# Performance work log

Hardware: AMD Instinct MI355X
Metric: run time of the kernel (lower is better)

The kernel has to match this reference:

```python
"""Hybrid parallel-head-group decoder layer (Hymba-style integration).

One trunk layer: pre-RMSNorm -> one combined input projection whose columns are
partitioned among three head groups that read the same normalised input:
  A) MoBA block-sparse causal attention (8 heads x 128, blocks of 256 keys,
     per-query top-3 fully-past blocks chosen by q . mean(k) plus own block),
  B) multi-scale causal pooling mixer (4 channel groups x 128, trailing windows
     2/4/8/16, mean minus token, per-group linear map, per-channel scale),
  C) cross-attention into 256 memory tokens (4 heads x 128).
Each branch is gated by SiLU(gate) of its own width (Mamba-style widening),
outputs are concatenated over head groups and sent through one output
projection, added to the residual stream; final RMSNorm. NoPE throughout.

Inputs:  x (BATCH, SEQ, D_MODEL), mem (BATCH, 256, D_MODEL), per-layer weights.
Output:  (BATCH, SEQ, D_MODEL).
"""
import jax, jax.numpy as jnp
from jax import lax
import numpy as np

D_MODEL = 2048
BATCH = 2
SEQ = 8192
DEPTH = 1

MEM_LEN = 256
HEAD_DIM = 128
D_MIX = D_MODEL
N_MOBA_HEADS = D_MIX // 2 // HEAD_DIM
MOBA_WIDTH = N_MOBA_HEADS * HEAD_DIM
N_MEM_HEADS = 4
MEM_WIDTH = N_MEM_HEADS * HEAD_DIM
POOL_WIDTH = D_MIX - MOBA_WIDTH - MEM_WIDTH
POOL_WINDOWS = (2, 4, 8, 16)
N_POOL_GROUPS = len(POOL_WINDOWS)
POOL_GROUP_DIM = POOL_WIDTH // N_POOL_GROUPS
MOBA_BLOCK = 256
MOBA_TOPK = 3
QUERY_CHUNK = 32
EPS = 1e-6
IN_SIZES = (MOBA_WIDTH, MOBA_WIDTH, MOBA_WIDTH, MOBA_WIDTH,
            POOL_WIDTH, POOL_WIDTH,
            MEM_WIDTH, MEM_WIDTH)
D_IN = sum(IN_SIZES)
IN_OFFSETS = [int(o) for o in np.cumsum(IN_SIZES)[:-1]]


def rmsnorm(x, g):
    xf = x.astype(jnp.float32)
    y = xf * lax.rsqrt(jnp.mean(xf * xf, axis=-1, keepdims=True) + EPS)
    return (y * g.astype(jnp.float32)).astype(x.dtype)


def moba_attention(q, k, v):
    """q, k, v: (B, S, H, Dh) -> (B, S, H, Dh). Causal MoBA with NoPE."""
    B, S, H, Dh = q.shape
    nb = -(-S // MOBA_BLOCK)
    s_pad = nb * MOBA_BLOCK
    pad = ((0, 0), (0, 0), (0, s_pad - S), (0, 0))
    q = jnp.pad(q.transpose(0, 2, 1, 3), pad)
    k = jnp.pad(k.transpose(0, 2, 1, 3), pad)
    v = jnp.pad(v.transpose(0, 2, 1, 3), pad)
    k_blk = k.reshape(B, H, nb, MOBA_BLOCK, Dh)
    v_blk = v.reshape(B, H, nb, MOBA_BLOCK, Dh)
    k_mean = jnp.mean(k_blk.astype(jnp.float32), axis=3)
    n_chunks = s_pad // QUERY_CHUNK
    q_chunks = q.reshape(B, H, n_chunks, QUERY_CHUNK, Dh).transpose(2, 0, 1, 3, 4)
    topk = min(MOBA_TOPK, nb - 1)
    scale = Dh ** -0.5
    b_ix = jnp.arange(B)[:, None, None, None]
    h_ix = jnp.arange(H)[None, :, None, None]
    blk_ids = jnp.arange(nb)

    def chunk(args):
        qc, c = args
        start = c * QUERY_CHUNK
        blk = start // MOBA_BLOCK
        qpos = start + jnp.arange(QUERY_CHUNK)
        kpos = blk * MOBA_BLOCK + jnp.arange(MOBA_BLOCK)
        k_own = lax.dynamic_index_in_dim(k_blk, blk, axis=2, keepdims=False)
        v_own = lax.dynamic_index_in_dim(v_blk, blk, axis=2, keepdims=False)
        s_own = jnp.einsum('bhqd,bhkd->bhqk', qc, k_own).astype(jnp.float32) * scale
        s_own = jnp.where(kpos[None, :] <= qpos[:, None], s_own, -jnp.inf)
        if topk == 0:
            p = jax.nn.softmax(s_own, axis=-1).astype(v.dtype)
            return jnp.einsum('bhqk,bhkd->bhqd', p, v_own)
        gate = jnp.einsum('bhqd,bhnd->bhqn', qc.astype(jnp.float32), k_mean)
        gate = jnp.where(blk_ids < blk, gate, -jnp.inf)
        _, idx = lax.top_k(gate, topk)
        valid = idx < blk
        k_sel = k_blk[b_ix, h_ix, idx]
        v_sel = v_blk[b_ix, h_ix, idx]
        s_sel = jnp.einsum('bhqd,bhqnkd->bhqnk', qc, k_sel).astype(jnp.float32) * scale
        s_sel = jnp.where(valid[..., None], s_sel, -jnp.inf)
        s_sel = s_sel.reshape(B, H, QUERY_CHUNK, topk * MOBA_BLOCK)
        p = jax.nn.softmax(jnp.concatenate([s_sel, s_own], axis=-1), axis=-1).astype(v.dtype)
        p_sel = p[..., :topk * MOBA_BLOCK].reshape(B, H, QUERY_CHUNK, topk, MOBA_BLOCK)
        p_own = p[..., topk * MOBA_BLOCK:]
        return (jnp.einsum('bhqnk,bhqnkd->bhqd', p_sel, v_sel)
                + jnp.einsum('bhqk,bhkd->bhqd', p_own, v_own))

    out = lax.map(chunk, (q_chunks, jnp.arange(n_chunks)))
    out = out.transpose(1, 0, 3, 2, 4).reshape(B, s_pad, H, Dh)
    return out[:, :S]


def multiscale_pool(u, w_pool, pool_scale):
    """u: (B, S, POOL_WIDTH). Causal trailing-window means minus token, per-group linear, per-channel scale."""
    B, S, _ = u.shape
    uf = u.astype(jnp.float32)
    cs = jnp.cumsum(uf, axis=1)
    t = jnp.arange(S)
    outs = []
    for g, w in enumerate(POOL_WINDOWS):
        csg = cs[..., g * POOL_GROUP_DIM:(g + 1) * POOL_GROUP_DIM]
        prev = jnp.pad(csg, ((0, 0), (w, 0), (0, 0)))[:, :S]
        cnt = jnp.minimum(t + 1, w).astype(jnp.float32)[None, :, None]
        outs.append((csg - prev) / cnt)
    pooled = jnp.stack(outs, axis=2) - uf.reshape(B, S, N_POOL_GROUPS, POOL_GROUP_DIM)
    mixed = jnp.einsum('bsgc,gcd->bsgd', pooled.astype(u.dtype), w_pool)
    return mixed.reshape(B, S, POOL_WIDTH) * pool_scale


def memory_attention(q, mem_k, mem_v):
    """q: (B,S,Hm,Dh); mem_k, mem_v: (B,M,Hm,Dh) -> (B,S,Hm,Dh)."""
    s = jnp.einsum('bshd,bmhd->bhsm', q, mem_k).astype(jnp.float32) * (HEAD_DIM ** -0.5)
    p = jax.nn.softmax(s, axis=-1).astype(mem_v.dtype)
    return jnp.einsum('bhsm,bmhd->bshd', p, mem_v)


def hybrid_layer(x, mem, norm_g, mem_norm_g, w_in, w_mem_kv, w_pool, pool_scale, w_out):
    B, S, _ = x.shape
    h = rmsnorm(x, norm_g)
    z = h @ w_in
    q_a, k_a, v_a, g_a, u_p, g_p, q_m, g_m = jnp.split(z, IN_OFFSETS, axis=-1)
    hd = (B, S, N_MOBA_HEADS, HEAD_DIM)
    y_a = moba_attention(q_a.reshape(hd), k_a.reshape(hd), v_a.reshape(hd))
    y_a = y_a.reshape(B, S, MOBA_WIDTH) * jax.nn.silu(g_a)
    y_p = multiscale_pool(u_p, w_pool, pool_scale) * jax.nn.silu(g_p)
    mem_h = rmsnorm(mem, mem_norm_g)
    mk, mv = jnp.split(mem_h @ w_mem_kv, 2, axis=-1)
    M = mem.shape[1]
    y_m = memory_attention(q_m.reshape(B, S, N_MEM_HEADS, HEAD_DIM),
                           mk.reshape(B, M, N_MEM_HEADS, HEAD_DIM),
                           mv.reshape(B, M, N_MEM_HEADS, HEAD_DIM))
    y_m = y_m.reshape(B, S, MEM_WIDTH) * jax.nn.silu(g_m)
    y = jnp.concatenate([y_a, y_p, y_m], axis=-1) @ w_out
    return x + y


def setup_inputs(seed: int = 0) -> dict:
    key = jax.random.key(seed)
    ks = jax.random.split(key, 11)
    f32 = jnp.float32
    x = jax.random.normal(ks[0], (BATCH, SEQ, D_MODEL), f32)
    mem = jax.random.normal(ks[1], (BATCH, MEM_LEN, D_MODEL), f32)
    norm_g = 1.0 + 0.02 * jax.random.normal(ks[2], (DEPTH, D_MODEL), f32)
    mem_norm_g = 1.0 + 0.02 * jax.random.normal(ks[3], (DEPTH, D_MODEL), f32)
    w_in = jax.random.normal(ks[4], (DEPTH, D_MODEL, D_IN), f32) * D_MODEL ** -0.5
    w_mem_kv = jax.random.normal(ks[5], (DEPTH, D_MODEL, 2 * MEM_WIDTH), f32) * D_MODEL ** -0.5
    w_pool = jax.random.normal(ks[6], (DEPTH, N_POOL_GROUPS, POOL_GROUP_DIM, POOL_GROUP_DIM), f32) * POOL_GROUP_DIM ** -0.5
    pool_scale = 1.0 + 0.1 * jax.random.normal(ks[7], (DEPTH, POOL_WIDTH), f32)
    w_out = jax.random.normal(ks[8], (DEPTH, D_MIX, D_MODEL), f32) * D_MIX ** -0.5
    final_norm_g = 1.0 + 0.02 * jax.random.normal(ks[9], (D_MODEL,), f32)
    return {"x": x, "mem": mem, "norm_g": norm_g, "mem_norm_g": mem_norm_g,
            "w_in": w_in, "w_mem_kv": w_mem_kv, "w_pool": w_pool,
            "pool_scale": pool_scale, "w_out": w_out, "final_norm_g": final_norm_g}


def reference(x, mem, norm_g, mem_norm_g, w_in, w_mem_kv, w_pool, pool_scale, w_out, final_norm_g):
    for l in range(DEPTH):
        x = hybrid_layer(x, mem, norm_g[l], mem_norm_g[l], w_in[l], w_mem_kv[l],
                         w_pool[l], pool_scale[l], w_out[l])
    return rmsnorm(x, final_norm_g)
```

## Files before the change

kernel.hip:

```cpp
#include <hip/hip_runtime.h>
#include <hip/hip_cooperative_groups.h>
#include <cstdio>
#include <cstdint>
namespace cg = cooperative_groups;
namespace pg8 {
#define PG8_LAS __attribute__((address_space(3)))
typedef unsigned short bf16_t;
typedef short bf16x8 __attribute__((ext_vector_type(8)));
typedef float f32x4 __attribute__((ext_vector_type(4)));
typedef unsigned u32x4 __attribute__((ext_vector_type(4)));
constexpr int BM = 256, BK = 64, HALF = 128, HTB = HALF * BK * 2  , STAGE_BYTES = 8 * HTB, NXCD = 8, WGM = 8;

__host__ __device__ __forceinline__ int lds_byte(int r, int c) { const int st = (r >> 4) * 2 + (c >> 5), rr = r & 15, cc = c & 31, ob = rr * 64 + cc * 2; return st * 1024 + (ob ^ (((ob >> 9) & 1) << 5)); }
__host__ __device__ __forceinline__ void stage_rc(int b, int& R, int& C) { const int st = b / 1024, sb = b % 1024, swz = sb ^ (((sb >> 9) & 1) << 5); R = (st >> 1) * 16 + swz / 64; C = (st & 1) * 32 + (swz % 64) / 2; }
__host__ __device__ __forceinline__ int perm32(int rho) { const int n = rho >> 4, i = rho & 15; return 8 * (i >> 2) + 4 * n + (i & 3); }

struct Unit { int pm, pn; };
struct Gemm { const bf16_t* A; const bf16_t* Bt; int M, N, K; };

struct StaticOrder {
    int nM, nN, nwg, G, c;
    __host__ __device__ void init(int M, int N, int G_, int c_) { nM = M / BM; nN = N / BM; nwg = nM * nN; G = G_; c = c_; }
    __host__ __device__ bool next(int i, Unit& u) const {
        const long L = (long)i * G + c; if (L >= nwg) return false;
// ... 13 lines not shown
    f32x2 q = t * 0.5307027145f + (-0.7265760135f); q = q * t + 0.7107068705f; q = q * t + (-0.142248368f); q = q * t + 0.127414796f; q = q * t;
    const f32x2 s = (v * v) * (-0.72134752044f);
    f32x2 e; e.x = __builtin_amdgcn_exp2f(s.x); e.y = __builtin_amdgcn_exp2f(s.y);
    const f32x2 m = v * (q * e), r = v - m;
    f32x2 o; o.x = v.x < 0.f ? m.x : r.x; o.y = v.y < 0.f ? m.y : r.y; return o;
}

template <int ACT  > struct EpiBf16 {
    static constexpr bool PERM = true, AFTER_DRAIN = false; static_assert(ACT == 0 || ACT == 1, "EpiBf16: ACT is 0 (none) or 1 (gelu_pk)");
    bf16_t* O; int ldc; const float* bias; int split_cols; size_t split_stride; float scale0;
    __device__ __forceinline__ void operator()(const f32x4 (&acc)[2][2][4][2], const Unit& u, int wr, int wc, int fr, int fq) const {
        const int row0 = u.pm * BM + wr * 64 + fr; int colt = u.pn * BM; bf16_t* base = O;
        float sc = 1.f; if (split_cols) { const int t = colt / split_cols; base += (size_t)t * split_stride; colt -= t * split_cols; if (t == 0) sc = scale0; }
        const int col0 = colt + wc * 32 + 8 * fq, bcol0 = u.pn * BM + wc * 32 + 8 * fq;
        f32x4 bv[2][2];
#pragma unroll
        for (int bj = 0; bj < 2; ++bj)
#pragma unroll
            for (int n = 0; n < 2; ++n) bv[bj][n] = bias ? *(const f32x4*)(bias + bcol0 + bj * HALF + 4 * n) : (f32x4){0.f, 0.f, 0.f, 0.f};
#pragma unroll
        for (int ai = 0; ai < 2; ++ai)
#pragma unroll
            for (int m = 0; m < 4; ++m) { bf16_t* rowp = base + (size_t)(row0 + ai * HALF + m * 16) * ldc + col0;
#pragma unroll
                for (int bj = 0; bj < 2; ++bj) { f32x4 v0 = acc[ai][bj][m][0] + bv[bj][0], v1 = acc[ai][bj][m][1] + bv[bj][1];
                    if (ACT == 1) { f32x2 a = gelu_pk((f32x2){v0[0], v0[1]}), b = gelu_pk((f32x2){v0[2], v0[3]}), c = gelu_pk((f32x2){v1[0], v1[1]}), d = gelu_pk((f32x2){v1[2], v1[3]});
                        v0 = (f32x4){a.x, a.y, b.x, b.y}; v1 = (f32x4){c.x, c.y, d.x, d.y}; }
                    v0 = v0 * sc; v1 = v1 * sc; u32x4 w; w.x = cvt_pk_bf16(v0[0], v0[1]); w.y = cvt_pk_bf16(v0[2], v0[3]); w.z = cvt_pk_bf16(v1[0], v1[1]); w.w = cvt_pk_bf16(v1[2], v1[3]);
                    *(u32x4*)(rowp + bj * HALF) = w; } }
    }
};
template <class Epi, class Sched, bool ALIGN_EPI = false, bool SP2 = false>
__device__ __forceinline__ void gemm_phase(PG8_LAS unsigned char* lds, const Gemm g, const Sched& S, const Epi& E) {
    const int tid = threadIdx.x, wid = __builtin_amdgcn_readfirstlane(tid >> 6), lane = tid & 63, wr = wid >> 2, wc = wid & 3, fr = lane & 15, fq = lane >> 4;
    const int K = g.K, nt = K / BK;
    unsigned voffA[2], voffB[2];
#pragma unroll
    for (int i = 0; i < 2; ++i) { int R, C; stage_rc(tid * 16 + i * 8192, R, C); const int Rb = Epi::PERM ? ((R & ~31) + perm32(R & 31)) : R;
        voffA[i] = (unsigned)(R * K + C) * 2u; voffB[i] = (unsigned)(Rb * K + C) * 2u; }
    const size_t kstep = (size_t)(BK * 2);
    const size_t hstep = (size_t)HALF * K * 2;
    const size_t tstep = 2 * hstep;
    const unsigned ldsw = (unsigned)wid * 1024u;
    const int aoff = lds_byte(wr * 64 + fr, fq * 8), boff = lds_byte(wc * 32 + fr, fq * 8);
#define PG8_SA(b, h) (((b) * 2 + (h)) * HTB)
#define PG8_SB(b, h) ((4 + (b) * 2 + (h)) * HTB)
#define PG8_STAGE(bufoff, gbase, voff) do { _Pragma("unroll") for (int _i = 0; _i < 2; ++_i) \
        __builtin_amdgcn_global_load_lds((const unsigned*)((const char*)(gbase) + (voff)[_i]), (PG8_LAS unsigned*)(lds + (bufoff) + ldsw + _i * 8192), 16, 0, 0); } while (0)
#define PG8_LDA(dst, b, h) do { _Pragma("unroll") for (int m = 0; m < 4; ++m) _Pragma("unroll") for (int k = 0; k < 2; ++k) dst[m][k] = *(const PG8_LAS bf16x8*)(lds + PG8_SA(b, h) + aoff + m * 2048 + k * 1024); } while (0)
#define PG8_LDB(dst, b, h) do { _Pragma("unroll") for (int n = 0; n < 2; ++n) _Pragma("unroll") for (int k = 0; k < 2; ++k) dst[n][k] = *(const PG8_LAS bf16x8*)(lds + PG8_SB(b, h) + boff + n * 2048 + k * 1024); } while (0)
#define PG8_MMA(ai, bj, At, Bt) do { __builtin_amdgcn_s_setprio(1); _Pragma("unroll") for (int m = 0; m < 4; ++m) _Pragma("unroll") for (int n = 0; n < 2; ++n) _Pragma("unroll") for (int k = 0; k < 2; ++k) \
        acc[ai][bj][m][n] = __builtin_amdgcn_mfma_f32_16x16x32_bf16(Bt[n][k], At[m][k], acc[ai][bj][m][n], 0, 0, 0); __builtin_amdgcn_s_setprio(0); } while (0)
#define PG8_WAIT_V(n) asm volatile("s_waitcnt vmcnt(" #n ")" ::: "memory")
#define PG8_WAIT_L(n) asm volatile("s_waitcnt lgkmcnt(" #n ")" ::: "memory")
#define PG8_BAR __builtin_amdgcn_s_barrier()
#define PG8_SCHED __builtin_amdgcn_sched_barrier(0)
    Unit cur, nxt; int ui = 0;
    if (!S.next(0, cur)) return;
    f32x4 acc[2][2][4][2];
#pragma unroll
    for (int a = 0; a < 2; ++a)
#pragma unroll
        for (int b = 0; b < 2; ++b)
#pragma unroll
            for (int m = 0; m < 4; ++m)
#pragma unroll
                for (int n = 0; n < 2; ++n) acc[a][b][m][n] = (f32x4){0.f, 0.f, 0.f, 0.f};
// ... 73 lines not shown
#undef PG8_STAGE
#undef PG8_LDA
#undef PG8_LDB
#undef PG8_MMA
#undef PG8_WAIT_V
#undef PG8_WAIT_L
#undef PG8_BAR
#undef PG8_SCHED
}
}
constexpr int BATCH = 2, SEQ = 8192, DM = 2048, NTOK = BATCH * SEQ, DIN = 6144, MEML = 256;
constexpr int NH = 8, HD = 128, NHM = 4, NBLK = 32, BLK = 256;
constexpr int ZQ = 0, ZK = 1024, ZV = 2048, ZGA = 3072, ZU = 4096, ZGP = 4608, ZQM = 5120, ZGM = 5632;
constexpr float EPS = 1e-6f;
constexpr float SM_C = 0.08838834764831845f * 1.4426950408889634f;

constexpr size_t MiB = 1u << 20;
constexpr size_t WS_CNT = 0; constexpr size_t WS_BAR = 524288, BAR_BYTES = 16384;
constexpr int MISC_OFF = 147456 - 64;
constexpr size_t WS_KMH = 1 * MiB, WS_KML = WS_KMH + 131072, WS_WPT = WS_KML + 131072;
constexpr size_t WS_MK = 2 * MiB;
constexpr size_t WS_MVT = 3 * MiB;
constexpr size_t WS_MEMH = 4 * MiB;
constexpr size_t WS_WMEMT = 6 * MiB;
constexpr size_t WS_WOUTT = 10 * MiB;
constexpr size_t WS_WINT = 18 * MiB;
constexpr size_t WS_LIST = 42 * MiB;
constexpr size_t WS_ML = 58 * MiB;
constexpr size_t WS_H = 64 * MiB;
constexpr size_t WS_Y = WS_H;
constexpr size_t WS_Z = 128 * MiB;
constexpr size_t WS_VT = 320 * MiB;
constexpr size_t WS_OP = 352 * MiB;
constexpr size_t WS_END = 448 * MiB;

constexpr int LDS_BYTES = 147456;
constexpr int KL_OFF = 0, KL_STRIDE = 272, VL_OFF = 256 * KL_STRIDE, VL_STRIDE = 528, PRE_OFF = VL_OFF + 128 * VL_STRIDE;
static_assert(PRE_OFF + 520 * 4 + 64 <= LDS_BYTES, "lds map");

#define LAS __attribute__((address_space(3)))
typedef unsigned short bf16;
typedef short bf16x8 __attribute__((ext_vector_type(8)));
typedef float f32x4 __attribute__((ext_vector_type(4)));
typedef float f32x16 __attribute__((ext_vector_type(16)));
typedef unsigned u32x4 __attribute__((ext_vector_type(4)));
typedef unsigned u32x2 __attribute__((ext_vector_type(2)));
typedef float f32x2_t __attribute__((ext_vector_type(2)));
typedef __bf16 bf16x2_t __attribute__((ext_vector_type(2)));
#define DI __device__ __forceinline__
DI unsigned cvtpk(float lo, float hi) { f32x2_t v = {lo, hi}; bf16x2_t b = __builtin_convertvector(v, bf16x2_t); return __builtin_bit_cast(unsigned, b); }
DI float bflo(unsigned u) { return __uint_as_float(u << 16); }
DI float bfhi(unsigned u) { return __uint_as_float(u & 0xffff0000u); }
DI float wave_sum(float v) {
#pragma unroll
    for (int o = 1; o < 64; o <<= 1) v += __shfl_xor(v, o);
    return v;
}
DI int crow(int i, int h) { return (i & 3) + 8 * (i >> 2) + 4 * h; }
DI int pi32(int r) { return (r & ~12) | ((r & 4) << 1) | ((r & 8) >> 1); }
DI float silu(float g) { return g / (1.0f + __expf(-g)); }
#define MFMA32(a, b, c) __builtin_amdgcn_mfma_f32_32x32x16_bf16((a), (b), (c), 0, 0, 0)

struct Params {
    const float *x, *mem, *norm_g, *mem_norm_g, *w_in, *w_mem_kv, *w_pool, *pool_scale, *w_out, *final_g;
    float* out; unsigned char* ws;
};

struct EpiResF32 {
    static constexpr bool PERM = false, AFTER_DRAIN = false;
    const float* base; float* out; int ldc;
    __device__ __forceinline__ void operator()(const pg8::f32x4 (&acc)[2][2][4][2], const pg8::Unit& u, int wr, int wc, int fr, int fq) const {
// ... 79 lines not shown
        if (causal) {
#pragma unroll
            for (int i = 0; i < 16; ++i) { const int kl = 32 * kt + 16 * (i >> 3) + 8 * hh + (i & 7); if (kl > qlocal) s[i] = -INFINITY; }
        }
        float mx = s[0];
#pragma unroll
        for (int i = 1; i < 16; ++i) mx = fmaxf(mx, s[i]);
        mx = fmaxf(mx, __shfl_xor(mx, 32));
        const float mn = fmaxf(m, mx);
        const float alpha = __builtin_amdgcn_exp2f((m - mn) * SM_C);
        const float mnc = mn * SM_C;
        float ps = 0.f;
#pragma unroll
        for (int i = 0; i < 16; ++i) { s[i] = __builtin_amdgcn_exp2f(s[i] * SM_C - mnc); ps += s[i]; }
        l = l * alpha + ps; m = mn;
#pragma unroll
        for (int dt = 0; dt < 4; ++dt)
#pragma unroll
            for (int i = 0; i < 16; ++i) o[dt][i] *= alpha;
        u32x4 p0, p1;
        p0.x = cvtpk(s[0], s[1]); p0.y = cvtpk(s[2], s[3]); p0.z = cvtpk(s[4], s[5]); p0.w = cvtpk(s[6], s[7]);
        p1.x = cvtpk(s[8], s[9]); p1.y = cvtpk(s[10], s[11]); p1.z = cvtpk(s[12], s[13]); p1.w = cvtpk(s[14], s[15]);
        const bf16x8 pb0 = __builtin_bit_cast(bf16x8, p0), pb1 = __builtin_bit_cast(bf16x8, p1);
        const LAS unsigned char* vp = vbase + kt * 64;
#pragma unroll
        for (int dt = 0; dt < 4; ++dt) {
            const bf16x8 v0 = *(const LAS bf16x8*)(vp + dt * 32 * VL_STRIDE);
            const bf16x8 v1 = *(const LAS bf16x8*)(vp + dt * 32 * VL_STRIDE + 32);
            o[dt] = MFMA32(v0, pb0, o[dt]);
            o[dt] = MFMA32(v1, pb1, o[dt]);
        }
    }
}
DI void load_kv(LAS unsigned char* lds, const bf16* Kg, size_t kstride, const bf16* Vg, size_t vstride, int tid) {
#pragma unroll
    for (int it = 0; it < 8; ++it) { const int id = tid + 512 * it, row = id >> 4, ch = id & 15;
        const u32x4 v = *(const u32x4*)(Kg + (size_t)row * kstride + ch * 8); *(LAS u32x4*)(lds + KL_OFF + row * KL_STRIDE + ch * 16) = v; }
#pragma unroll
    for (int it = 0; it < 8; ++it) { const int id = tid + 512 * it, d = id >> 5, ch = id & 31;
        const u32x4 v = *(const u32x4*)(Vg + (size_t)d * vstride + ch * 8); *(LAS u32x4*)(lds + VL_OFF + d * VL_STRIDE + ch * 16) = v; }
}
DI void load_q(bf16x8 (&qf)[8], const bf16* qrow, int hh) {
#pragma unroll
    for (int d0 = 0; d0 < 8; ++d0) qf[d0] = *(const bf16x8*)(qrow + 16 * d0 + 8 * hh);
}

typedef __attribute__((address_space(1))) unsigned gu32;
#define XB_TMO      128
#define XB_XCNT(j)  (256  + 64 * (j))
#define XB_XSUB(j)  (1280 + 64 * (j))
#define XB_XGEN(j)  (2304 + 64 * (j))
#define XB_TOP      3328
#define XB_TOPGEN   3392
#define XCD_BAR_WORDS 3456
#define XB_SPIN_CAP (1u << 18)

__device__ __forceinline__ unsigned xb_ld(unsigned* p)              { return __hip_atomic_load(p, __ATOMIC_RELAXED, __HIP_MEMORY_SCOPE_AGENT); }
__device__ __forceinline__ unsigned xb_add(unsigned* p, unsigned v) { return __hip_atomic_fetch_add(p, v, __ATOMIC_RELAXED, __HIP_MEMORY_SCOPE_AGENT); }
__device__ __forceinline__ unsigned xb_xcc_id() { return (unsigned)__builtin_amdgcn_s_getreg((3 << 11) | 20) & 0xFu; }
#define XB_SPIN(cond, bar) do { unsigned _sp = 0; while (cond) { __builtin_amdgcn_s_sleep(1); \
    if ((++_sp & 255u) == 0u) { if (xb_ld(&(bar)[XB_TMO])) break; if (_sp > XB_SPIN_CAP) { atomicAdd(&(bar)[XB_TMO], 1u); break; } } } } while (0)

struct XcdBarrier {
    unsigned* bar; unsigned x;
    volatile LAS unsigned* st;
};

// ... 200 lines not shown
            const int tok = T0 + r, tpos = tok & (SEQ - 1);
            const int cnt = (tpos + 1 < win) ? tpos + 1 : win;
            const float fc = (float)cnt;
            f32x16 acc[4];
#pragma unroll
            for (int dt = 0; dt < 4; ++dt)
#pragma unroll
                for (int ii = 0; ii < 16; ++ii) acc[dt][ii] = 0.f;
            const bf16* up = Z + (size_t)tok * DIN + ZU + g * 128 + 8 * hh;
            const bf16* wp = WPT + (size_t)g * 16384 + (size_t)r * 128 + 8 * hh;
            for (int kk = 0; kk < 8; ++kk) {
                float sm[8];
                const u32x4 u0 = *(const u32x4*)(up + 16 * kk);
                sm[0] = bflo(u0.x); sm[1] = bfhi(u0.x); sm[2] = bflo(u0.y); sm[3] = bfhi(u0.y); sm[4] = bflo(u0.z); sm[5] = bfhi(u0.z); sm[6] = bflo(u0.w); sm[7] = bfhi(u0.w);
                float own[8];
#pragma unroll
                for (int e = 0; e < 8; ++e) own[e] = sm[e];
                for (int w = 1; w < win; ++w) {
                    if (w < cnt) {
                        const u32x4 u = *(const u32x4*)(up + 16 * kk - (size_t)w * DIN);
                        sm[0] += bflo(u.x); sm[1] += bfhi(u.x); sm[2] += bflo(u.y); sm[3] += bfhi(u.y); sm[4] += bflo(u.z); sm[5] += bfhi(u.z); sm[6] += bflo(u.w); sm[7] += bfhi(u.w);
                    }
                }
                u32x4 pa;
                pa.x = cvtpk(sm[0] / fc - own[0], sm[1] / fc - own[1]); pa.y = cvtpk(sm[2] / fc - own[2], sm[3] / fc - own[3]);
                pa.z = cvtpk(sm[4] / fc - own[4], sm[5] / fc - own[5]); pa.w = cvtpk(sm[6] / fc - own[6], sm[7] / fc - own[7]);
                const bf16x8 a = __builtin_bit_cast(bf16x8, pa);
#pragma unroll
                for (int dt = 0; dt < 4; ++dt) { const bf16x8 bb = *(const bf16x8*)(wp + (size_t)dt * 32 * 128 + 16 * kk); acc[dt] = MFMA32(a, bb, acc[dt]); }
            }
#pragma unroll
            for (int dt = 0; dt < 4; ++dt) {
                const int col = g * 128 + 32 * dt + r; const float ps = p.pool_scale[col];
#pragma unroll
                for (int ii = 0; ii < 16; ++ii) {
                    const size_t t2 = (size_t)(T0 + crow(ii, hh));
                    const float gp = bflo((unsigned)Z[t2 * DIN + ZGP + col]);
                    Y[t2 * DM + 1024 + col] = (bf16)(cvtpk(acc[dt][ii] * ps * silu(gp), 0.f) & 0xffffu);
                }
            }
        }
    }
    xcd_barrier(bar);

    for (int ph = 4; ph <= 5; ++ph) {
        LAS unsigned* pre = (LAS unsigned*)(lds + PRE_OFF);
        int it0, it1;
        if (ph == 4) {
            const unsigned nch = (gcount[tid] + 255u) >> 8;
            unsigned v = nch;
#pragma unroll
            for (int off = 1; off < 64; off <<= 1) { const unsigned n = __shfl_up(v, off); if (lane >= off) v += n; }
            if (lane == 63) pre[516 + wave] = v;
            __syncthreads();
            unsigned wb = 0;
            for (int w = 0; w < wave; ++w) wb += pre[516 + w];
            pre[tid + 1] = wb + v; if (tid == 0) pre[0] = 0u;
            __syncthreads();
            const unsigned T = pre[512];
            it0 = (int)(((unsigned long long)T * (unsigned)bx) / (unsigned)G); it1 = (int)(((unsigned long long)T * (unsigned)(bx + 1)) / (unsigned)G);
        } else { it0 = 0; it1 = 0; for (int x = bx; x < 768; x += G) ++it1; }
        int cur = -1;
        for (int itn = it0; itn < it1; ++itn) {
            int kind, b, h, jblk = 0, chunk = 0, qt = 0; unsigned cnt = 0; int lid = 0;
            if (ph == 4) {
                int lo = 0, hi2 = 512;
                while (hi2 - lo > 1) { const int mid = (lo + hi2) >> 1; if (pre[mid] <= (unsigned)itn) lo = mid; else hi2 = mid; }
                lid = lo; chunk = itn - (int)pre[lid]; kind = 0; jblk = lid & 31; h = (lid >> 5) & 7; b = lid >> 8; cnt = gcount[lid];
            } else {
                const int idx = bx + (itn - it0) * G;
                if (idx < 512) { kind = 1; jblk = idx & 31; h = (idx >> 5) & 7; b = idx >> 8; lid = idx; }
                else { const int mi = idx - 512; kind = 2; b = mi >> 7; h = (mi >> 5) & 3; qt = mi & 31; lid = 1024 + (mi >> 5); }
            }
            const int key = (ph == 4) ? lid : (kind == 1 ? lid : lid);
            if (ph == 5 || key != cur) {
                __syncthreads();
                if (kind == 2) load_kv(lds, MK + (size_t)(b * MEML) * 512 + h * HD, 512, MVT + (size_t)((b * NHM + h) * 128) * 256, 256, tid);
                else load_kv(lds, Z + ((size_t)b * SEQ + (size_t)jblk * BLK) * DIN + ZK + h * HD, DIN, VT + (size_t)((b * NH + h) * 128) * SEQ + jblk * BLK, SEQ, tid);
                __syncthreads();
                cur = key;
            }
            bool active = true, valid = true; int s_q, slot = 0;
            if (kind == 0) {
                const unsigned base = (unsigned)chunk * 256u + (unsigned)wave * 32u;
                active = base < cnt;
                unsigned e_i = base + (unsigned)r; valid = e_i < cnt; if (!valid) e_i = cnt - 1u;
                const unsigned e = active ? LIST[(size_t)lid * 8192 + e_i] : 0u;
                s_q = (int)(e & 0xffffu); slot = (int)(e >> 16);
            } else if (kind == 1) s_q = jblk * BLK + wave * 32 + r;
            else s_q = qt * BLK + wave * 32 + r;
            if (!active) continue;
            const size_t tok = (size_t)b * SEQ + s_q;
            bf16x8 qf[8]; load_q(qf, Z + tok * DIN + (kind == 2 ? ZQM : ZQ) + h * HD, hh);
            f32x16 o[4]; float m, l;
            attn_core(lds, qf, kind == 1 ? wave + 1 : 8, kind == 1, wave * 32 + r, r, hh, o, m, l);
            l += __shfl_xor(l, 32);
            const float m2 = m * SM_C;
            if (kind == 0) {
                if (valid) {
                    const float inv = 1.0f / l;
                    bf16* op = OP + (((size_t)slot * NTOK + tok) * NH + h) * HD + 4 * hh;
#pragma unroll
                    for (int dt = 0; dt < 4; ++dt)
#pragma unroll
                        for (int g4 = 0; g4 < 4; ++g4) { u32x2 w; w.x = cvtpk(o[dt][4 * g4] * inv, o[dt][4 * g4 + 1] * inv); w.y = cvtpk(o[dt][4 * g4 + 2] * inv, o[dt][4 * g4 + 3] * inv);
                            *(u32x2*)(op + 32 * dt + 8 * g4) = w; }
                    if (hh == 0) { f32x2_t ml = {m2, l}; MLB[((size_t)slot * NTOK + tok) * NH + h] = ml; }
                }
            } else if (kind == 1) {
                const int nv = jblk < 3 ? jblk : 3;
                float mk[3], lk[3]; float M = m2;
#pragma unroll
                for (int k = 0; k < 3; ++k) { mk[k] = -1e30f; lk[k] = 0.f; if (k < nv) { const f32x2_t ml = MLB[((size_t)k * NTOK + tok) * NH + h]; mk[k] = ml.x; lk[k] = ml.y; M = fmaxf(M, ml.x); } }
                const float w0 = __builtin_amdgcn_exp2f(m2 - M); float L = l * w0; float wk[3];
#pragma unroll
                for (int k = 0; k < 3; ++k) { wk[k] = (k < nv) ? lk[k] * __builtin_amdgcn_exp2f(mk[k] - M) : 0.f; L += wk[k]; }
                const float inv = 1.0f / L;
                const bf16* gp = Z + tok * DIN + ZGA + h * HD + 4 * hh;
                bf16* yp = Y + tok * DM + h * HD + 4 * hh;
#pragma unroll
                for (int dt = 0; dt < 4; ++dt)
#pragma unroll
                    for (int g4 = 0; g4 < 4; ++g4) {
                        float a0 = o[dt][4 * g4] * w0, a1 = o[dt][4 * g4 + 1] * w0, a2 = o[dt][4 * g4 + 2] * w0, a3 = o[dt][4 * g4 + 3] * w0;
#pragma unroll
                        for (int k = 0; k < 3; ++k) if (k < nv) {
                            const u32x2 pv = *(const u32x2*)(OP + (((size_t)k * NTOK + tok) * NH + h) * HD + 4 * hh + 32 * dt + 8 * g4);
                            a0 += wk[k] * bflo(pv.x); a1 += wk[k] * bfhi(pv.x); a2 += wk[k] * bflo(pv.y); a3 += wk[k] * bfhi(pv.y);
                        }
                        const u32x2 gv = *(const u32x2*)(gp + 32 * dt + 8 * g4);
                        u32x2 w; w.x = cvtpk(a0 * inv * silu(bflo(gv.x)), a1 * inv * silu(bfhi(gv.x))); w.y = cvtpk(a2 * inv * silu(bflo(gv.y)), a3 * inv * silu(bfhi(gv.y)));
                        *(u32x2*)(yp + 32 * dt + 8 * g4) = w;
                    }
            } else {
                const float inv = 1.0f / l;
                const bf16* gp = Z + tok * DIN + ZGM + h * HD + 4 * hh;
                bf16* yp = Y + tok * DM + 1536 + h * HD + 4 * hh;
#pragma unroll
                for (int dt = 0; dt < 4; ++dt)
#pragma unroll
                    for (int g4 = 0; g4 < 4; ++g4) {
                        const u32x2 gv = *(const u32x2*)(gp + 32 * dt + 8 * g4);
                        u32x2 w; w.x = cvtpk(o[dt][4 * g4] * inv * silu(bflo(gv.x)), o[dt][4 * g4 + 1] * inv * silu(bfhi(gv.x)));
                        w.y = cvtpk(o[dt][4 * g4 + 2] * inv * silu(bflo(gv.y)), o[dt][4 * g4 + 3] * inv * silu(bfhi(gv.y)));
                        *(u32x2*)(yp + 32 * dt + 8 * g4) = w;
                    }
            }
        }
        __syncthreads();
        xcd_barrier(bar);
    }

    {
        pg8::Gemm g{Y, WOUTT, NTOK, DM, DM}; pg8::StaticOrder S; S.init(NTOK, DM, G, bx);
        EpiResF32 E{p.x, p.out, DM};
        pg8::gemm_phase<EpiResF32, pg8::StaticOrder, true, true>(lds, g, S, E);
    }
    xcd_barrier(bar);

    for (int m = gw; m < NTOK; m += NGW) rms_row_f32(p.out + (size_t)m * DM, p.final_g, lane);
}

extern "C" void kernel_launch(void* const* d_in, const int* in_sizes, int n_in, void* d_out, int out_size, void* d_ws, size_t ws_size, hipStream_t stream) {
    static int grid = 0;
    if (grid == 0) {
        if (n_in != 10 || in_sizes[0] != NTOK * DM || out_size != NTOK * DM || ws_size < WS_END) {
            fprintf(stderr, "kernel_launch: unexpected shapes (n_in %d, in0 %d, out %d, ws %zu)\n", n_in, n_in > 0 ? in_sizes[0] : -1, out_size, ws_size); grid = -1; return; }
        int dev = 0, cus = 0, per_cu = 0;
        hipGetDevice(&dev); hipDeviceGetAttribute(&cus, hipDeviceAttributeMultiprocessorCount, dev);
        if (hipFuncSetAttribute((const void*)hybrid_fwd, hipFuncAttributeMaxDynamicSharedMemorySize, LDS_BYTES) != hipSuccess) { fprintf(stderr, "kernel_launch: hipFuncSetAttribute failed\n"); grid = -1; return; }
        if (hipOccupancyMaxActiveBlocksPerMultiprocessor(&per_cu, (const void*)hybrid_fwd, 512, LDS_BYTES) != hipSuccess || per_cu < 1) { fprintf(stderr, "kernel_launch: occupancy query says %d\n", per_cu); per_cu = 1; }
        (void)hipGetLastError();
        grid = cus;
    }
    if (grid < 0) return;
    Params p{};
    p.x = (const float*)d_in[0]; p.mem = (const float*)d_in[1]; p.norm_g = (const float*)d_in[2]; p.mem_norm_g = (const float*)d_in[3];
    p.w_in = (const float*)d_in[4]; p.w_mem_kv = (const float*)d_in[5]; p.w_pool = (const float*)d_in[6]; p.pool_scale = (const float*)d_in[7];
    p.w_out = (const float*)d_in[8]; p.final_g = (const float*)d_in[9]; p.out = (float*)d_out; p.ws = (unsigned char*)d_ws;
    if (hipMemsetAsync((char*)d_ws + WS_BAR, 0, BAR_BYTES, stream) != hipSuccess) { fprintf(stderr, "memset failed\n"); return; }
    void* args[] = {&p};
    hipError_t e = hipLaunchCooperativeKernel((const void*)hybrid_fwd, dim3(grid), dim3(512), args, LDS_BYTES, stream);
    if (e != hipSuccess) fprintf(stderr, "cooperative launch failed: %s (grid %d)\n", hipGetErrorString(e), grid);
}
```

Before: 1.110 ms.

## Merge attention phases into one dynamically scheduled pass with separate combine phase

Merges the past-block MoBA attention and own-block/memory attention phases into a single work pass. Each block loads one KV tile and waves grab 32-query units through an LDS atomic counter, with the own-block causal tiles treated as a fourth partial slot. The cross-block softmax merge and gating move to a separate elementwise combine phase. This removes one grid barrier and balances load better, at the cost of an extra workspace slot, more global traffic for partial results, and an added combine barrier. It also adds a non-online softmax core over all 256 keys, batches the gate loads in the pooling epilogue, and adds asm register hints.

```diff
diff --git a/kernel.hip b/kernel.hip
--- a/kernel.hip
+++ b/kernel.hip
@@ -69,7 +69,8 @@
 };
 template <class Epi, class Sched, bool ALIGN_EPI = false, bool SP2 = false>
 __device__ __forceinline__ void gemm_phase(PG8_LAS unsigned char* lds, const Gemm g, const Sched& S, const Epi& E) {
-    const int tid = threadIdx.x, wid = __builtin_amdgcn_readfirstlane(tid >> 6), lane = tid & 63, wr = wid >> 2, wc = wid & 3, fr = lane & 15, fq = lane >> 4;
+    int tid_ = threadIdx.x; asm volatile("" : "+v"(tid_));
+    const int tid = tid_, wid = __builtin_amdgcn_readfirstlane(tid >> 6), lane = tid & 63, wr = wid >> 2, wc = wid & 3, fr = lane & 15, fq = lane >> 4;
     const int K = g.K, nt = K / BK;
     unsigned voffA[2], voffB[2];
 #pragma unroll
@@ -209,11 +210,11 @@
 constexpr size_t WS_Z = 128 * MiB;
 constexpr size_t WS_VT = 320 * MiB;
 constexpr size_t WS_OP = 352 * MiB;
-constexpr size_t WS_END = 448 * MiB;
+constexpr size_t WS_END = 480 * MiB;
 
 constexpr int LDS_BYTES = 147456;
 constexpr int KL_OFF = 0, KL_STRIDE = 272, VL_OFF = 256 * KL_STRIDE, VL_STRIDE = 528, PRE_OFF = VL_OFF + 128 * VL_STRIDE;
-static_assert(PRE_OFF + 520 * 4 + 64 <= LDS_BYTES, "lds map");
+static_assert(PRE_OFF + 532 * 4 <= 147456 - 64, "lds map");
 
 #define LAS __attribute__((address_space(3)))
 typedef unsigned short bf16;
@@ -359,7 +360,77 @@
         }
     }
 }
-DI void load_kv(LAS unsigned char* lds, const bf16* Kg, size_t kstride, const bf16* Vg, size_t vstride, int tid) {
+DI void attn_core2(const LAS unsigned char* lds, const bf16x8 (&qf)[8], bool causal, int qlocal, int r, int hh, f32x16 (&o)[4], float& m2, float& l) {
+    const LAS unsigned char* kbase = lds + KL_OFF + pi32(r) * KL_STRIDE + 16 * hh;
+    const LAS unsigned char* vbase = lds + VL_OFF + r * VL_STRIDE + 16 * hh;
+    f32x16 s[8];
+#pragma unroll
+    for (int kt = 0; kt < 8; ++kt) {
+        f32x16 a;
+#pragma unroll
+        for (int i = 0; i < 16; ++i) a[i] = 0.f;
+        const LAS unsigned char* kp = kbase + kt * 32 * KL_STRIDE;
+#pragma unroll
+        for (int d0 = 0; d0 < 8; ++d0) { const bf16x8 kf = *(const LAS bf16x8*)(kp + 32 * d0); a = MFMA32(kf, qf[d0], a); }
+        s[kt] = a;
+    }
+    if (causal) {
+        const int qh = qlocal - 8 * hh;
+#pragma unroll
+        for (int kt = 0; kt < 8; ++kt)
+#pragma unroll
+            for (int i = 0; i < 16; ++i) { if (32 * kt + 16 * (i >> 3) + (i & 7) > qh) s[kt][i] = -INFINITY; }
+    }
+    float mx = s[0][0];
+#pragma unroll
+    for (int kt = 0; kt < 8; ++kt)
+#pragma unroll
+        for (int i = 0; i < 16; ++i) mx = fmaxf(mx, s[kt][i]);
+    mx = fmaxf(mx, __shfl_xor(mx, 32));
+    const float mc = mx * SM_C;
+    float ls = 0.f;
+    u32x4 pb[8][2];
+#pragma unroll
+    for (int kt = 0; kt < 8; ++kt) {
+        float e[16];
+#pragma unroll
+        for (int i = 0; i < 16; ++i) { e[i] = __builtin_amdgcn_exp2f(s[kt][i] * SM_C - mc); ls += e[i]; }
+        pb[kt][0].x = cvtpk(e[0], e[1]); pb[kt][0].y = cvtpk(e[2], e[3]); pb[kt][0].z = cvtpk(e[4], e[5]); pb[kt][0].w = cvtpk(e[6], e[7]);
+        pb[kt][1].x = cvtpk(e[8], e[9]); pb[kt][1].y = cvtpk(e[10], e[11]); pb[kt][1].z = cvtpk(e[12], e[13]); pb[kt][1].w = cvtpk(e[14], e[15]);
+    }
+#pragma unroll
+    for (int dt = 0; dt < 4; ++dt)
+#pragma unroll
+        for (int i = 0; i < 16; ++i) o[dt][i] = 0.f;
+#pragma unroll
+    for (int kt = 0; kt < 8; ++kt) {
+        const LAS unsigned char* vp = vbase + kt * 64;
+#pragma unroll
+        for (int dt = 0; dt < 4; ++dt) {
+            const bf16x8 v0 = *(const LAS bf16x8*)(vp + dt * 32 * VL_STRIDE);
+            const bf16x8 v1 = *(const LAS bf16x8*)(vp + dt * 32 * VL_STRIDE + 32);
+            o[dt] = MFMA32(v0, __builtin_bit_cast(bf16x8, pb[kt][0]), o[dt]);
+            o[dt] = MFMA32(v1, __builtin_bit_cast(bf16x8, pb[kt][1]), o[dt]);
+        }
+    }
+    l = ls + __shfl_xor(ls, 32);
+    m2 = mc;
+}
+DI void store_row_bf16(bf16* rowp, const f32x16 (&o)[4], float sc, int hh, bool pred) {
+#pragma unroll
+    for (int dt = 0; dt < 4; ++dt)
+#pragma unroll
+        for (int a = 0; a < 2; ++a) {
+            const unsigned xa = cvtpk(o[dt][8 * a] * sc, o[dt][8 * a + 1] * sc), xb = cvtpk(o[dt][8 * a + 2] * sc, o[dt][8 * a + 3] * sc);
+            const unsigned ya = cvtpk(o[dt][8 * a + 4] * sc, o[dt][8 * a + 5] * sc), yb = cvtpk(o[dt][8 * a + 6] * sc, o[dt][8 * a + 7] * sc);
+            const auto r1 = __builtin_amdgcn_permlane32_swap(xa, ya, false, false);
+            const auto r2 = __builtin_amdgcn_permlane32_swap(xb, yb, false, false);
+            u32x4 w; w.x = r1[0]; w.y = r2[0]; w.z = r1[1]; w.w = r2[1];
+            if (pred) *(u32x4*)(rowp + 32 * dt + 16 * a + 8 * hh) = w;
+        }
+}
+DI void load_kv(LAS unsigned char* lds, const bf16* Kg, size_t kstride, const bf16* Vg, size_t vstride, int tid_in) {
+    int tid = tid_in; asm volatile("" : "+v"(tid));
 #pragma unroll
     for (int it = 0; it < 8; ++it) { const int id = tid + 512 * it, row = id >> 4, ch = id & 15;
         const u32x4 v = *(const u32x4*)(Kg + (size_t)row * kstride + ch * 8); *(LAS u32x4*)(lds + KL_OFF + row * KL_STRIDE + ch * 16) = v; }
@@ -626,23 +697,25 @@
 #pragma unroll
             for (int dt = 0; dt < 4; ++dt) {
                 const int col = g * 128 + 32 * dt + r; const float ps = p.pool_scale[col];
+                bf16 gpv[16];
+#pragma unroll
+                for (int ii = 0; ii < 16; ++ii) gpv[ii] = Z[(size_t)(T0 + crow(ii, hh)) * DIN + ZGP + col];
 #pragma unroll
                 for (int ii = 0; ii < 16; ++ii) {
                     const size_t t2 = (size_t)(T0 + crow(ii, hh));
-                    const float gp = bflo((unsigned)Z[t2 * DIN + ZGP + col]);
-                    Y[t2 * DM + 1024 + col] = (bf16)(cvtpk(acc[dt][ii] * ps * silu(gp), 0.f) & 0xffffu);
+                    Y[t2 * DM + 1024 + col] = (bf16)(cvtpk(acc[dt][ii] * ps * silu(bflo((unsigned)gpv[ii])), 0.f) & 0xffffu);
                 }
             }
         }
     }
     xcd_barrier(bar);
 
-    for (int ph = 4; ph <= 5; ++ph) {
+    {
         LAS unsigned* pre = (LAS unsigned*)(lds + PRE_OFF);
-        int it0, it1;
-        if (ph == 4) {
-            const unsigned nch = (gcount[tid] + 255u) >> 8;
-            unsigned v = nch;
+        LAS unsigned* ctr = pre + 528;
+        {
+            const unsigned nun = ((gcount[tid] + 31u) >> 5) + 8u;
+            unsigned v = nun;
 #pragma unroll
             for (int off = 1; off < 64; off <<= 1) { const unsigned n = __shfl_up(v, off); if (lane >= off) v += n; }
             if (lane == 63) pre[516 + wave] = v;
@@ -651,99 +724,94 @@
             for (int w = 0; w < wave; ++w) wb += pre[516 + w];
             pre[tid + 1] = wb + v; if (tid == 0) pre[0] = 0u;
             __syncthreads();
-            const unsigned T = pre[512];
-            it0 = (int)(((unsigned long long)T * (unsigned)bx) / (unsigned)G); it1 = (int)(((unsigned long long)T * (unsigned)(bx + 1)) / (unsigned)G);
-        } else { it0 = 0; it1 = 0; for (int x = bx; x < 768; x += G) ++it1; }
-        int cur = -1;
-        for (int itn = it0; itn < it1; ++itn) {
-            int kind, b, h, jblk = 0, chunk = 0, qt = 0; unsigned cnt = 0; int lid = 0;
-            if (ph == 4) {
-                int lo = 0, hi2 = 512;
-                while (hi2 - lo > 1) { const int mid = (lo + hi2) >> 1; if (pre[mid] <= (unsigned)itn) lo = mid; else hi2 = mid; }
-                lid = lo; chunk = itn - (int)pre[lid]; kind = 0; jblk = lid & 31; h = (lid >> 5) & 7; b = lid >> 8; cnt = gcount[lid];
-            } else {
-                const int idx = bx + (itn - it0) * G;
-                if (idx < 512) { kind = 1; jblk = idx & 31; h = (idx >> 5) & 7; b = idx >> 8; lid = idx; }
-                else { const int mi = idx - 512; kind = 2; b = mi >> 7; h = (mi >> 5) & 3; qt = mi & 31; lid = 1024 + (mi >> 5); }
-            }
-            const int key = (ph == 4) ? lid : (kind == 1 ? lid : lid);
-            if (ph == 5 || key != cur) {
-                __syncthreads();
-                if (kind == 2) load_kv(lds, MK + (size_t)(b * MEML) * 512 + h * HD, 512, MVT + (size_t)((b * NHM + h) * 128) * 256, 256, tid);
-                else load_kv(lds, Z + ((size_t)b * SEQ + (size_t)jblk * BLK) * DIN + ZK + h * HD, DIN, VT + (size_t)((b * NH + h) * 128) * SEQ + jblk * BLK, SEQ, tid);
-                __syncthreads();
-                cur = key;
-            }
-            bool active = true, valid = true; int s_q, slot = 0;
-            if (kind == 0) {
-                const unsigned base = (unsigned)chunk * 256u + (unsigned)wave * 32u;
-                active = base < cnt;
-                unsigned e_i = base + (unsigned)r; valid = e_i < cnt; if (!valid) e_i = cnt - 1u;
-                const unsigned e = active ? LIST[(size_t)lid * 8192 + e_i] : 0u;
-                s_q = (int)(e & 0xffffu); slot = (int)(e >> 16);
-            } else if (kind == 1) s_q = jblk * BLK + wave * 32 + r;
-            else s_q = qt * BLK + wave * 32 + r;
-            if (!active) continue;
-            const size_t tok = (size_t)b * SEQ + s_q;
-            bf16x8 qf[8]; load_q(qf, Z + tok * DIN + (kind == 2 ? ZQM : ZQ) + h * HD, hh);
-            f32x16 o[4]; float m, l;
-            attn_core(lds, qf, kind == 1 ? wave + 1 : 8, kind == 1, wave * 32 + r, r, hh, o, m, l);
-            l += __shfl_xor(l, 32);
-            const float m2 = m * SM_C;
-            if (kind == 0) {
-                if (valid) {
-                    const float inv = 1.0f / l;
-                    bf16* op = OP + (((size_t)slot * NTOK + tok) * NH + h) * HD + 4 * hh;
-#pragma unroll
-                    for (int dt = 0; dt < 4; ++dt)
-#pragma unroll
-                        for (int g4 = 0; g4 < 4; ++g4) { u32x2 w; w.x = cvtpk(o[dt][4 * g4] * inv, o[dt][4 * g4 + 1] * inv); w.y = cvtpk(o[dt][4 * g4 + 2] * inv, o[dt][4 * g4 + 3] * inv);
-                            *(u32x2*)(op + 32 * dt + 8 * g4) = w; }
-                    if (hh == 0) { f32x2_t ml = {m2, l}; MLB[((size_t)slot * NTOK + tok) * NH + h] = ml; }
+        }
+        const unsigned TL = (unsigned)__builtin_amdgcn_readfirstlane((int)pre[512]), T = TL + 8u * 256u;
+        unsigned u = (unsigned)__builtin_amdgcn_readfirstlane((int)(((unsigned long long)T * (unsigned)bx) / (unsigned)G));
+        const unsigned u1 = (unsigned)__builtin_amdgcn_readfirstlane((int)(((unsigned long long)T * (unsigned)(bx + 1)) / (unsigned)G));
+        while (u < u1) {
+            int lid; unsigned lstart, lendf;
+            if (u >= TL) { const unsigned k = (u - TL) >> 8; lid = 512 + (int)k; lstart = TL + 256u * k; lendf = lstart + 256u; }
+            else { int lo = 0, hi2 = 512; while (hi2 - lo > 1) { const int mid = (lo + hi2) >> 1; if ((unsigned)__builtin_amdgcn_readfirstlane((int)pre[mid]) <= u) lo = mid; else hi2 = mid; } lid = lo;
+                   lstart = (unsigned)__builtin_amdgcn_readfirstlane((int)pre[lid]); lendf = (unsigned)__builtin_amdgcn_readfirstlane((int)pre[lid + 1]); }
+            const unsigned lend = lendf < u1 ? lendf : u1;
+            const bool ismem = lid >= 512;
+            const int b = ismem ? ((lid - 512) >> 2) : (lid >> 8), h = ismem ? ((lid - 512) & 3) : ((lid >> 5) & 7), jblk = lid & 31;
+            __syncthreads();
+            if (ismem) load_kv(lds, MK + (size_t)(b * MEML) * 512 + h * HD, 512, MVT + (size_t)((b * NHM + h) * 128) * 256, 256, tid);
+            else load_kv(lds, Z + ((size_t)b * SEQ + (size_t)jblk * BLK) * DIN + ZK + h * HD, DIN, VT + (size_t)((b * NH + h) * 128) * SEQ + jblk * BLK, SEQ, tid);
+            if (tid == 0) *ctr = u;
+            __syncthreads();
+            const unsigned cnt = ismem ? 0u : (unsigned)__builtin_amdgcn_readfirstlane((int)gcount[lid]);
+            const unsigned ng = (cnt + 31u) >> 5;
+            for (;;) {
+                unsigned my = 0;
+                if (lane == 0) my = atomicAdd((unsigned*)ctr, 1u);
+                my = (unsigned)__builtin_amdgcn_readfirstlane((int)my);
+                if (my >= lend) break;
+                const unsigned ui = my - lstart;
+                int s_q, slot = 3, qloc = 0; bool valid = true, causal = false;
+                if (ismem) s_q = (int)ui * 32 + r;
+                else if (ui < ng) {
+                    unsigned e_i = ui * 32u + (unsigned)r; valid = e_i < cnt; if (!valid) e_i = cnt - 1u;
+                    const unsigned e = LIST[(size_t)lid * 8192 + e_i];
+                    s_q = (int)(e & 0xffffu); slot = (int)(e >> 16);
+                } else { const int qt = 7 - (int)(ui - ng); s_q = jblk * BLK + qt * 32 + r; qloc = qt * 32 + r; causal = true; }
+                const size_t tok = (size_t)b * SEQ + s_q;
+                bf16x8 qf[8]; load_q(qf, Z + tok * DIN + (ismem ? ZQM : ZQ) + h * HD, hh);
+                f32x16 o[4]; float m2, l;
+                attn_core2(lds, qf, causal, qloc, r, hh, o, m2, l);
+                const float inv = 1.0f / l;
+                if (ismem) {
+                    const bf16* gp = Z + tok * DIN + ZGM + h * HD + 4 * hh;
+#pragma unroll
+                    for (int dt = 0; dt < 4; ++dt) {
+                        u32x2 gv[4];
+#pragma unroll
+                        for (int g4 = 0; g4 < 4; ++g4) gv[g4] = *(const u32x2*)(gp + 32 * dt + 8 * g4);
+#pragma unroll
+                        for (int g4 = 0; g4 < 4; ++g4) {
+                            o[dt][4 * g4] *= silu(bflo(gv[g4].x)); o[dt][4 * g4 + 1] *= silu(bfhi(gv[g4].x)); o[dt][4 * g4 + 2] *= silu(bflo(gv[g4].y)); o[dt][4 * g4 + 3] *= silu(bfhi(gv[g4].y)); }
+                    }
                 }
-            } else if (kind == 1) {
-                const int nv = jblk < 3 ? jblk : 3;
-                float mk[3], lk[3]; float M = m2;
-#pragma unroll
-                for (int k = 0; k < 3; ++k) { mk[k] = -1e30f; lk[k] = 0.f; if (k < nv) { const f32x2_t ml = MLB[((size_t)k * NTOK + tok) * NH + h]; mk[k] = ml.x; lk[k] = ml.y; M = fmaxf(M, ml.x); } }
-                const float w0 = __builtin_amdgcn_exp2f(m2 - M); float L = l * w0; float wk[3];
-#pragma unroll
-                for (int k = 0; k < 3; ++k) { wk[k] = (k < nv) ? lk[k] * __builtin_amdgcn_exp2f(mk[k] - M) : 0.f; L += wk[k]; }
-                const float inv = 1.0f / L;
-                const bf16* gp = Z + tok * DIN + ZGA + h * HD + 4 * hh;
-                bf16* yp = Y + tok * DM + h * HD + 4 * hh;
-#pragma unroll
-                for (int dt = 0; dt < 4; ++dt)
-#pragma unroll
-                    for (int g4 = 0; g4 < 4; ++g4) {
-                        float a0 = o[dt][4 * g4] * w0, a1 = o[dt][4 * g4 + 1] * w0, a2 = o[dt][4 * g4 + 2] * w0, a3 = o[dt][4 * g4 + 3] * w0;
-#pragma unroll
-                        for (int k = 0; k < 3; ++k) if (k < nv) {
-                            const u32x2 pv = *(const u32x2*)(OP + (((size_t)k * NTOK + tok) * NH + h) * HD + 4 * hh + 32 * dt + 8 * g4);
-                            a0 += wk[k] * bflo(pv.x); a1 += wk[k] * bfhi(pv.x); a2 += wk[k] * bflo(pv.y); a3 += wk[k] * bfhi(pv.y);
-                        }
-                        const u32x2 gv = *(const u32x2*)(gp + 32 * dt + 8 * g4);
-                        u32x2 w; w.x = cvtpk(a0 * inv * silu(bflo(gv.x)), a1 * inv * silu(bfhi(gv.x))); w.y = cvtpk(a2 * inv * silu(bflo(gv.y)), a3 * inv * silu(bfhi(gv.y)));
-                        *(u32x2*)(yp + 32 * dt + 8 * g4) = w;
-                    }
-            } else {
-                const float inv = 1.0f / l;
-                const bf16* gp = Z + tok * DIN + ZGM + h * HD + 4 * hh;
-                bf16* yp = Y + tok * DM + 1536 + h * HD + 4 * hh;
-#pragma unroll
-                for (int dt = 0; dt < 4; ++dt)
-#pragma unroll
-                    for (int g4 = 0; g4 < 4; ++g4) {
-                        const u32x2 gv = *(const u32x2*)(gp + 32 * dt + 8 * g4);
-                        u32x2 w; w.x = cvtpk(o[dt][4 * g4] * inv * silu(bflo(gv.x)), o[dt][4 * g4 + 1] * inv * silu(bfhi(gv.x)));
-                        w.y = cvtpk(o[dt][4 * g4 + 2] * inv * silu(bflo(gv.y)), o[dt][4 * g4 + 3] * inv * silu(bfhi(gv.y)));
-                        *(u32x2*)(yp + 32 * dt + 8 * g4) = w;
-                    }
-            }
+                bf16* rowp = ismem ? (Y + tok * DM + 1536 + h * HD) : (OP + (((size_t)slot * NTOK + tok) * NH + h) * HD);
+                store_row_bf16(rowp, o, inv, hh, valid);
+                if (!ismem && valid && hh == 0) { f32x2_t ml = {m2, l}; MLB[((size_t)slot * NTOK + tok) * NH + h] = ml; }
+            }
+            u = lend;
         }
         __syncthreads();
-        xcd_barrier(bar);
-    }
+    }
+    xcd_barrier(bar);
+
+    for (int it = bx; it < NTOK / 4; it += G) {
+        int tid5 = threadIdx.x; asm volatile("" : "+v"(tid5));
+        const size_t tok = (size_t)4 * it + (tid5 >> 7); const int c = tid5 & 127, h = c >> 4;
+        const int blk = (int)(tok & (SEQ - 1)) >> 8, nv = blk < 3 ? blk : 3;
+        f32x2_t ml[4]; u32x4 pv[4];
+#pragma unroll
+        for (int k = 0; k < 4; ++k) { ml[k] = MLB[((size_t)k * NTOK + tok) * NH + h]; pv[k] = *(const u32x4*)(OP + ((size_t)k * NTOK + tok) * (NH * HD) + c * 8); }
+        const u32x4 gv = *(const u32x4*)(Z + tok * DIN + ZGA + c * 8);
+        float M = ml[3].x;
+#pragma unroll
+        for (int k = 0; k < 3; ++k) if (k < nv) M = fmaxf(M, ml[k].x);
+        float wk[4], L = 0.f;
+#pragma unroll
+        for (int k = 0; k < 4; ++k) { wk[k] = (k == 3 || k < nv) ? ml[k].y * __builtin_amdgcn_exp2f(ml[k].x - M) : 0.f; L += wk[k]; }
+        const float inv = 1.0f / L;
+        float acc[8];
+#pragma unroll
+        for (int e = 0; e < 8; ++e) acc[e] = 0.f;
+#pragma unroll
+        for (int k = 0; k < 4; ++k) if (k == 3 || k < nv) {
+            acc[0] += wk[k] * bflo(pv[k].x); acc[1] += wk[k] * bfhi(pv[k].x); acc[2] += wk[k] * bflo(pv[k].y); acc[3] += wk[k] * bfhi(pv[k].y);
+            acc[4] += wk[k] * bflo(pv[k].z); acc[5] += wk[k] * bfhi(pv[k].z); acc[6] += wk[k] * bflo(pv[k].w); acc[7] += wk[k] * bfhi(pv[k].w);
+        }
+        u32x4 w;
+        w.x = cvtpk(acc[0] * inv * silu(bflo(gv.x)), acc[1] * inv * silu(bfhi(gv.x))); w.y = cvtpk(acc[2] * inv * silu(bflo(gv.y)), acc[3] * inv * silu(bfhi(gv.y)));
+        w.z = cvtpk(acc[4] * inv * silu(bflo(gv.z)), acc[5] * inv * silu(bfhi(gv.z))); w.w = cvtpk(acc[6] * inv * silu(bflo(gv.w)), acc[7] * inv * silu(bfhi(gv.w)));
+        *(u32x4*)(Y + tok * DM + c * 8) = w;
+    }
+    xcd_barrier(bar);
 
     {
         pg8::Gemm g{Y, WOUTT, NTOK, DM, DM}; pg8::StaticOrder S; S.init(NTOK, DM, G, bx);
@@ -752,7 +820,8 @@
     }
     xcd_barrier(bar);
 
-    for (int m = gw; m < NTOK; m += NGW) rms_row_f32(p.out + (size_t)m * DM, p.final_g, lane);
+    { int lane7 = threadIdx.x & 63; asm volatile("" : "+v"(lane7));
+      for (int m = gw; m < NTOK; m += NGW) rms_row_f32(p.out + (size_t)m * DM, p.final_g, lane7); }
 }
 
 extern "C" void kernel_launch(void* const* d_in, const int* in_sizes, int n_in, void* d_out, int out_size, void* d_ws, size_t ws_size, hipStream_t stream) {
```

After: 1.006 ms. -9.3%, faster.
